# Kernel tuning notes

Measured on AMD Instinct MI355X. Metric: run time of the kernel, lower is better.

Reference implementation:

```python
import math
import jax, jax.numpy as jnp
from jax import lax

D_MODEL = 1024
BATCH = 16
SEQ = 2048
DEPTH = 2

GRID_W = 64
CTX_LEN = 256
N_SUB = 3
D_FF = 2816
EPS = 1e-6
ROPE_THETA = 10000.0
ROPE_DIM = 64
Q_BLOCK = 128
DA_HEADS = 4
DA_DH = 64
DA_DV = 2 * DA_DH
RET_HEADS = 4
RET_DK = 64
RET_DV = 128
RET_CHUNK = 128
GQA_HEADS = 8
GQA_KV = 2
GQA_DH = 64
N_BRANCH = 3
BRANCH_W = 512

PROJ_NAMES = ('a_q', 'a_k', 'a_v', 'b_q', 'b_k', 'b_v', 'b_g', 'c_q', 'c_k', 'c_v', 'gate')
PROJ_SIZES = (DA_HEADS * 2 * DA_DH, DA_HEADS * 2 * DA_DH, DA_HEADS * DA_DV,
              RET_HEADS * RET_DK, RET_HEADS * RET_DK, RET_HEADS * RET_DV, RET_HEADS * RET_DV,
              GQA_HEADS * GQA_DH, GQA_KV * GQA_DH, GQA_KV * GQA_DH, N_BRANCH * D_MODEL)
IN_COLS = sum(PROJ_SIZES)
KV_NAMES = ('a_k', 'a_v', 'b_k', 'b_v', 'c_k', 'c_v')


def rms_norm(x, g):
    xf = x.astype(jnp.float32)
    y = xf * lax.rsqrt(jnp.mean(xf * xf, axis=-1, keepdims=True) + EPS)
    return (y * g.astype(jnp.float32)).astype(x.dtype)


def axial_rope(n_tok, dim):
    rows = n_tok // GRID_W
    row = jnp.repeat(jnp.arange(rows, dtype=jnp.float32), GRID_W)
    col = jnp.tile(jnp.arange(GRID_W, dtype=jnp.float32), rows)
    n_freq = dim // 4
    inv = ROPE_THETA ** (-jnp.arange(n_freq, dtype=jnp.float32) / n_freq)
    ang = jnp.concatenate([row[:, None] * inv, col[:, None] * inv], axis=-1)
    return jnp.cos(ang), jnp.sin(ang)


def apply_rope(x, cos, sin):
    cos, sin = cos.astype(x.dtype), sin.astype(x.dtype)
    x1, x2 = jnp.split(x, 2, axis=-1)
    return jnp.concatenate([x1 * cos - x2 * sin, x1 * sin + x2 * cos], axis=-1)


def proj_spans():
    spans, lo = {}, 0
    for name, size in zip(PROJ_NAMES, PROJ_SIZES):
        spans[name] = (lo, lo + size)
        lo += size
    return spans


def project(y, w, names):
    spans = proj_spans()
    sel = [spans[nm] for nm in names]
    w_sel = w if names == PROJ_NAMES else jnp.concatenate([w[:, lo:hi] for lo, hi in sel], axis=1)
    p = y @ w_sel
    out, o = {}, 0
    for nm, (lo, hi) in zip(names, sel):
        out[nm] = p[..., o:o + hi - lo]
        o += hi - lo
    return out


def heads(t, n_heads, d):
    b, n, _ = t.shape
    return t.reshape(b, n, n_heads, d).transpose(0, 2, 1, 3)


def merge_heads(t):
    b, h, n, d = t.shape
    return t.transpose(0, 2, 1, 3).reshape(b, n, h * d)


def diff_heads(t):
    b, n, _ = t.shape
    return t.reshape(b, n, DA_HEADS, 2, DA_DH).transpose(0, 2, 3, 1, 4)


def gqa_q_heads(t):
    b, n, _ = t.shape
    return t.reshape(b, n, GQA_KV, GQA_HEADS // GQA_KV, GQA_DH).transpose(0, 2, 3, 1, 4)


def sweep_query_blocks(block_fn, q):
    *lead, n, d = q.shape
    nb = n // Q_BLOCK
    qb = jnp.moveaxis(q.reshape(*lead, nb, Q_BLOCK, d), -3, 0)
    ob = jnp.moveaxis(lax.map(block_fn, qb), 0, -3)
    return ob.reshape(*ob.shape[:-3], n, ob.shape[-1])


def diff_attention(q, k, v, lam):
    scale = DA_DH ** -0.5
    def block(qb):
        s = jnp.einsum('bhcqd,bhctd->bhcqt', qb, k).astype(jnp.float32) * scale
        p = jax.nn.softmax(s, axis=-1)
        a = p[:, :, 0] - lam * p[:, :, 1]
        return jnp.einsum('bhqt,bhtv->bhqv', a.astype(v.dtype), v)
    return sweep_query_blocks(block, q)


def gqa_attention(q, k, v):
    scale = GQA_DH ** -0.5
    def block(qb):
        s = jnp.einsum('bgrqd,bgtd->bgrqt', qb, k).astype(jnp.float32) * scale
        p = jax.nn.softmax(s, axis=-1)
        return jnp.einsum('bgrqt,bgtd->bgrqd', p.astype(v.dtype), v)
    return sweep_query_blocks(block, q)


def retention_chunks(q, k, v, log_gamma, state0):
    b, h, n, _ = q.shape
    dv = v.shape[-1]
    nc = n // RET_CHUNK
    pos = jnp.arange(RET_CHUNK, dtype=jnp.float32)
    rel = pos[:, None] - pos[None, :]
    intra = jnp.where(rel >= 0, jnp.exp(log_gamma[:, None, None] * jnp.maximum(rel, 0.0)), 0.0)
    q_dec = jnp.exp(log_gamma[:, None] * (pos + 1.0))[..., None]
    k_dec = jnp.exp(log_gamma[:, None] * (RET_CHUNK - 1.0 - pos))[..., None]
    s_dec = jnp.exp(log_gamma * RET_CHUNK)[:, None, None]

    def to_chunks(t):
        return jnp.moveaxis(t.astype(jnp.float32).reshape(b, h, nc, RET_CHUNK, t.shape[-1]), 2, 0)

    def step(state, qkv):
        qc, kc, vc = qkv
        att = jnp.einsum('bhid,bhjd->bhij', qc, kc) * intra
        o = jnp.einsum('bhij,bhjv->bhiv', att, vc) + jnp.einsum('bhid,bhdv->bhiv', qc * q_dec, state)
        state = state * s_dec + jnp.einsum('bhjd,bhjv->bhdv', kc * k_dec, vc)
        return state, o

    state, o = lax.scan(step, state0, (to_chunks(q), to_chunks(k), to_chunks(v)))
    return jnp.moveaxis(o, 0, 2).reshape(b, h, n, dv), state


def retention_state(k, v, log_gamma):
    n = k.shape[2]
    w = jnp.exp(log_gamma[:, None] * (n - 1.0 - jnp.arange(n, dtype=jnp.float32)))
    return jnp.einsum('bhjd,bhjv->bhdv', k.astype(jnp.float32) * w[..., None], v.astype(jnp.float32))


def sub_mod(mod, s):
    return mod[:, :, s, 0], mod[:, :, s, 1], mod[:, :, s, 2]


def ffn_sublayer(h, mod3, g_pre, g_post, w_i, w_o):
    shift, scale, gate = mod3
    y = rms_norm(h, g_pre) * (1 + scale) + shift
    a, u = jnp.split(y @ w_i, 2, axis=-1)
    y = (jax.nn.silu(a) * u) @ w_o
    return h + 0.5 * gate * rms_norm(y, g_post)


def merge_branches(outs, gate_pre, b_gate, w_branch, w_out):
    g = jax.nn.sigmoid((gate_pre + b_gate).reshape(*gate_pre.shape[:-1], N_BRANCH, D_MODEL))
    merged = sum(g[..., i, :] * (o @ w_branch[i]) for i, o in enumerate(outs))
    return merged @ w_out


def mixer_sublayer(h, hc, mod3, mod3_c, g_pre, g_post, w_in, b_gate, diff_lambda, diff_norm_g,
                   ret_logit, ret_norm_g, qk_norm_g, w_branch, w_out, lam_init, need_ctx):
    b, n, _ = h.shape
    shift, scale, gate = mod3
    cshift, cscale, cgate = mod3_c
    pl = project(rms_norm(h, g_pre) * (1 + scale) + shift, w_in, PROJ_NAMES)
    pc = project(rms_norm(hc, g_pre) * (1 + cscale) + cshift, w_in, PROJ_NAMES if need_ctx else KV_NAMES)
    cos, sin = axial_rope(n, ROPE_DIM)
    rope = lambda t: apply_rope(t, cos, sin)
    cat = lambda t_lat, t_ctx: jnp.concatenate([t_lat, t_ctx], axis=-2)
    flip = lambda t: t[:, :, ::-1]

    lq1, lk1, lq2, lk2 = diff_lambda.astype(jnp.float32)
    lam = jnp.exp(jnp.sum(lq1 * lk1)) - jnp.exp(jnp.sum(lq2 * lk2)) + lam_init
    ka_c, va_c = diff_heads(pc['a_k']), heads(pc['a_v'], DA_HEADS, DA_DV)
    diff_out = lambda o: merge_heads(rms_norm(o, diff_norm_g) * (1.0 - lam_init))
    oa = diff_out(diff_attention(rope(diff_heads(pl['a_q'])),
                                 cat(rope(diff_heads(pl['a_k'])), ka_c),
                                 cat(heads(pl['a_v'], DA_HEADS, DA_DV), va_c), lam))

    lg = jax.nn.log_sigmoid(ret_logit.astype(jnp.float32))
    kb_c, vb_c = heads(pc['b_k'], RET_HEADS, RET_DK), heads(pc['b_v'], RET_HEADS, RET_DV)
    if need_ctx:
        zero = jnp.zeros((b, RET_HEADS, RET_DK, RET_DV), jnp.float32)
        qb_c = heads(pc['b_q'], RET_HEADS, RET_DK) * RET_DK ** -0.5
        o_cf, s_f = retention_chunks(qb_c, kb_c, vb_c, lg[0], zero)
        o_cb, s_b = retention_chunks(flip(qb_c), flip(kb_c), flip(vb_c), lg[1], zero)
    else:
        s_f = retention_state(kb_c, vb_c, lg[0])
        s_b = retention_state(flip(kb_c), flip(vb_c), lg[1])
    qb = rope(heads(pl['b_q'], RET_HEADS, RET_DK)) * RET_DK ** -0.5
    kb = rope(heads(pl['b_k'], RET_HEADS, RET_DK))
    vb = heads(pl['b_v'], RET_HEADS, RET_DV)
    o_f, _ = retention_chunks(qb, kb, vb, lg[0], s_f)
    o_b, _ = retention_chunks(flip(qb), flip(kb), flip(vb), lg[1], s_b)
    ret_out = lambda o, g: merge_heads(rms_norm(o.astype(h.dtype), ret_norm_g)) * jax.nn.silu(g)
    ob = ret_out(o_f + flip(o_b), pl['b_g'])

    kc_c = rms_norm(heads(pc['c_k'], GQA_KV, GQA_DH), qk_norm_g[1])
    vc_c = heads(pc['c_v'], GQA_KV, GQA_DH)
    def gqa_out(o):
        bb, gg, rr, nn, dd = o.shape
        return o.transpose(0, 3, 1, 2, 4).reshape(bb, nn, gg * rr * dd)
    oc = gqa_out(gqa_attention(rope(rms_norm(gqa_q_heads(pl['c_q']), qk_norm_g[0])),
                               cat(rope(rms_norm(heads(pl['c_k'], GQA_KV, GQA_DH), qk_norm_g[1])), kc_c),
                               cat(heads(pl['c_v'], GQA_KV, GQA_DH), vc_c)))

    out = merge_branches((oa, ob, oc), pl['gate'], b_gate, w_branch, w_out)
    h = h + gate * rms_norm(out, g_post)
    if not need_ctx:
        return h, None

    oa_c = diff_out(diff_attention(diff_heads(pc['a_q']), ka_c, va_c, lam))
    ob_c = ret_out(o_cf + flip(o_cb), pc['b_g'])
    oc_c = gqa_out(gqa_attention(rms_norm(gqa_q_heads(pc['c_q']), qk_norm_g[0]), kc_c, vc_c))
    out_c = merge_branches((oa_c, ob_c, oc_c), pc['gate'], b_gate, w_branch, w_out)
    hc = hc + cgate * rms_norm(out_c, g_post)
    return h, hc


def setup_inputs(seed: int = 0) -> dict:
    key = jax.random.key(seed)
    ks = jax.random.split(key, 18)
    f32 = jnp.float32
    nrm = lambda k, shape, s: jax.random.normal(k, shape, f32) * s
    gamma0 = 1.0 - 2.0 ** (-5.0 - jnp.arange(RET_HEADS, dtype=f32))
    return {
        'x': nrm(ks[0], (BATCH, SEQ, D_MODEL), 1.0),
        'c': nrm(ks[1], (BATCH, D_MODEL), 1.0),
        'ctx': nrm(ks[2], (BATCH, CTX_LEN, D_MODEL), 1.0),
        'c_ctx': nrm(ks[3], (D_MODEL,), 1.0),
        'w_mod': nrm(ks[4], (DEPTH, D_MODEL, 3 * N_SUB * D_MODEL), 0.5 * D_MODEL ** -0.5),
        'b_mod': nrm(ks[5], (DEPTH, 3 * N_SUB * D_MODEL), 0.02),
        'norm_g': 1.0 + nrm(ks[6], (DEPTH, 2 * N_SUB, D_MODEL), 0.05),
        'w_ffn_in': nrm(ks[7], (DEPTH, 2, D_MODEL, 2 * D_FF), D_MODEL ** -0.5),
        'w_ffn_out': nrm(ks[8], (DEPTH, 2, D_FF, D_MODEL), D_FF ** -0.5),
        'w_in': nrm(ks[9], (DEPTH, D_MODEL, IN_COLS), D_MODEL ** -0.5),
        'b_gate': nrm(ks[10], (DEPTH, N_BRANCH * D_MODEL), 0.02),
        'diff_lambda': nrm(ks[11], (DEPTH, 4, DA_DH), 0.1),
        'diff_norm_g': 1.0 + nrm(ks[12], (DEPTH, DA_DV), 0.05),
        'ret_decay_logit': jnp.log(gamma0 / (1.0 - gamma0))[None, None, :] + nrm(ks[13], (DEPTH, 2, RET_HEADS), 0.1),
        'ret_norm_g': 1.0 + nrm(ks[14], (DEPTH, RET_DV), 0.05),
        'qk_norm_g': 1.0 + nrm(ks[15], (DEPTH, 2, GQA_DH), 0.05),
        'w_branch': nrm(ks[16], (DEPTH, N_BRANCH, BRANCH_W, D_MODEL), BRANCH_W ** -0.5),
        'w_out': nrm(ks[17], (DEPTH, D_MODEL, D_MODEL), D_MODEL ** -0.5),
# ... rest of the reference not shown
```

## Files before the change

### kernel.hip

```cpp
#include <hip/hip_runtime.h>
#include <hip/hip_cooperative_groups.h>
#include <cstdio>
#include <cstdint>
namespace cg = cooperative_groups;

#ifndef MK_PER_PHASE
#define MK_PER_PHASE 0
#endif

#define LAS __attribute__((address_space(3)))
typedef unsigned short bf16_t;
typedef short bf16x8 __attribute__((ext_vector_type(8)));
typedef short s16x4 __attribute__((ext_vector_type(4)));
typedef float f32x4 __attribute__((ext_vector_type(4)));
typedef float f32x2 __attribute__((ext_vector_type(2)));
typedef unsigned u32x4 __attribute__((ext_vector_type(4)));
typedef unsigned u32x2 __attribute__((ext_vector_type(2)));
typedef __bf16 bf16v2 __attribute__((ext_vector_type(2)));

constexpr int DM = 1024, NB = 16, SEQ = 2048, CTXL = 256, TPB = 2304, NT = NB * TPB, DFF = 2816, DEPTH = 2;
constexpr int QKVC = 3840, GATEC = 3072, INC = 6912, MODC = 9216;
constexpr float EPS = 1e-6f;
constexpr int NTHREADS = 512;
constexpr int LDS_BYTES = 131072;

constexpr size_t WS_P    = 0;
constexpr size_t WS_G8   = WS_P + (size_t)NT * QKVC * 2;
constexpr size_t WS_Y    = WS_G8 + (size_t)NT * GATEC;
constexpr size_t WS_HC   = WS_Y + (size_t)NT * DM * 2;
constexpr size_t WS_WFI  = WS_HC + (size_t)NB * CTXL * DM * 4;
constexpr size_t WS_WFO  = WS_WFI + (size_t)2 * DFF * DM * 2;
constexpr size_t WS_WMI  = WS_WFO + (size_t)DM * DFF * 2;
constexpr size_t WS_WMB  = WS_WMI + (size_t)INC * DM * 2;
constexpr size_t WS_WMO  = WS_WMB + (size_t)3 * DM * 512 * 2;
constexpr size_t WS_MOD  = WS_WMO + (size_t)DM * DM * 2;
constexpr size_t WS_ROPE = WS_MOD + (size_t)DEPTH * 17 * MODC * 4;
constexpr size_t WS_MISC = WS_ROPE + 64 * 16 * 8;
constexpr size_t WS_END  = WS_MISC + 1024;

struct Params {
    const float *x, *c, *ctx, *c_ctx, *w_mod, *b_mod, *norm_g, *w_ffn_in, *w_ffn_out, *w_in, *b_gate,
                *diff_lambda, *diff_norm_g, *ret_logit, *ret_norm_g, *qk_norm_g, *w_branch, *w_out;
    float* out; unsigned char* ws; int ph_lo, ph_hi;
};

__device__ __forceinline__ int opaque_tid() { int t = (int)threadIdx.x; asm volatile("" : "+v"(t)); return t; }
__device__ __forceinline__ int opaque_bid() { int t = (int)blockIdx.x; asm volatile("" : "+s"(t)); return t; }
__device__ __forceinline__ unsigned pk_bf16(float lo, float hi) { f32x2 v = {lo, hi}; bf16v2 r = __builtin_convertvector(v, bf16v2); return __builtin_bit_cast(unsigned, r); }
__device__ __forceinline__ float bf_lo(unsigned u) { return __uint_as_float(u << 16); }
__device__ __forceinline__ float bf_hi(unsigned u) { return __uint_as_float(u & 0xffff0000u); }
__device__ __forceinline__ float wave_sum(float v) {
    v += __shfl_xor(v, 32); v += __shfl_xor(v, 16); v += __shfl_xor(v, 8); v += __shfl_xor(v, 4); v += __shfl_xor(v, 2); v += __shfl_xor(v, 1); return v; }
__device__ __forceinline__ float fast_sigmoid(float a) { return __frcp_rn(1.0f + __expf(-a)); }
__device__ __forceinline__ float fast_silu(float a) { return a * fast_sigmoid(a); }

namespace pg8 {
constexpr int BM = 256, BK = 64, HALF = 128, HTB = HALF * BK * 2, STAGE_BYTES = 8 * HTB, NXCD = 8, WGM = 8;
__device__ __forceinline__ int lds_byte(int r, int c) { const int st = (r >> 4) * 2 + (c >> 5), rr = r & 15, cc = c & 31, ob = rr * 64 + cc * 2; return st * 1024 + (ob ^ (((ob >> 9) & 1) << 5)); }
__device__ __forceinline__ void stage_rc(int b, int& R, int& C) { const int st = b / 1024, sb = b % 1024, swz = sb ^ (((sb >> 9) & 1) << 5); R = (st >> 1) * 16 + swz / 64; C = (st & 1) * 32 + (swz % 64) / 2; }
__device__ __forceinline__ int perm32(int rho) { const int n = rho >> 4, i = rho & 15; return 8 * (i >> 2) + 4 * n + (i & 3); }

struct Unit { int pm, pn, br, pad; size_t aoff, boff; };
struct Gemm { const bf16_t* A; const bf16_t* Bt; int lda, ldb, K, pad; };

struct Order {
    int nM, nN, nwg, G, c, latent_only, reps, pad;
    size_t a_tile, b_tile, a_rep0, a_rep1, a_rep2, b_rep;
    __device__ __forceinline__ void init(int nM_, int nN_, int latent_only_, int reps_, int lda, int ldb, size_t ar1 = 0, size_t ar2 = 0, size_t brep = 0) {
// ... 72 lines not shown
                    for (int bj = 0; bj < 2; ++bj) { const f32x4 v0 = acc[ai][bj][m][0] + bv[bj][0], v1 = acc[ai][bj][m][1] + bv[bj][1];
                        unsigned q[8];
#pragma unroll
                        for (int j = 0; j < 4; ++j) { q[j] = (unsigned)__float2uint_rn(fast_sigmoid(v0[j]) * 255.0f); q[4 + j] = (unsigned)__float2uint_rn(fast_sigmoid(v1[j]) * 255.0f); }
                        u32x2 w; w.x = q[0] | (q[1] << 8) | (q[2] << 16) | (q[3] << 24); w.y = q[4] | (q[5] << 8) | (q[6] << 16) | (q[7] << 24);
                        *(u32x2*)(rowp + bj * HALF) = w; } }
        }
    }
};
struct EpiMerge {
    bf16_t* O; const unsigned char* G8;
    __device__ __forceinline__ void operator()(const f32x4 (&acc)[2][2][4][2], const Unit& u, int wr, int wc, int fr, int fq) const {
        const int row0 = u.pm * BM + wr * 64 + fr, col0 = u.pn * BM + wc * 32 + 8 * fq;
        const float s = 1.0f / 255.0f;
#pragma unroll
        for (int ai = 0; ai < 2; ++ai)
#pragma unroll
            for (int m = 0; m < 4; ++m) { const size_t r = (size_t)(row0 + ai * HALF + m * 16);
                bf16_t* rowp = O + r * DM + col0; const unsigned char* gp = G8 + r * GATEC + u.br * DM + col0;
#pragma unroll
                for (int bj = 0; bj < 2; ++bj) { const f32x4 v0 = acc[ai][bj][m][0], v1 = acc[ai][bj][m][1];
                    const u32x2 gq = *(const u32x2*)(gp + bj * HALF);
                    float o[8];
                    o[0] = v0[0] * (s * (float)(gq.x & 255u)); o[1] = v0[1] * (s * (float)((gq.x >> 8) & 255u)); o[2] = v0[2] * (s * (float)((gq.x >> 16) & 255u)); o[3] = v0[3] * (s * (float)(gq.x >> 24));
                    o[4] = v1[0] * (s * (float)(gq.y & 255u)); o[5] = v1[1] * (s * (float)((gq.y >> 8) & 255u)); o[6] = v1[2] * (s * (float)((gq.y >> 16) & 255u)); o[7] = v1[3] * (s * (float)(gq.y >> 24));
                    if (u.br > 0) { const u32x4 old = *(const u32x4*)(rowp + bj * HALF);
                        o[0] += bf_lo(old.x); o[1] += bf_hi(old.x); o[2] += bf_lo(old.y); o[3] += bf_hi(old.y); o[4] += bf_lo(old.z); o[5] += bf_hi(old.z); o[6] += bf_lo(old.w); o[7] += bf_hi(old.w); }
                    u32x4 w; w.x = pk_bf16(o[0], o[1]); w.y = pk_bf16(o[2], o[3]); w.z = pk_bf16(o[4], o[5]); w.w = pk_bf16(o[6], o[7]);
                    *(u32x4*)(rowp + bj * HALF) = w; } }
    }
};

template <class Epi>
__device__ __forceinline__ void gemm_phase(LAS unsigned char* lds, const Gemm g, const Order& S, const Epi& E) {
    const int tid = opaque_tid(), wid = __builtin_amdgcn_readfirstlane(tid >> 6), lane = tid & 63, wr = wid >> 2, wc = wid & 3, fr = lane & 15, fq = lane >> 4;
    const int K = g.K, nt = K / BK;
    unsigned voffA[2], voffB[2];
#pragma unroll
    for (int i = 0; i < 2; ++i) { int R, C; stage_rc(tid * 16 + i * 8192, R, C); const int Rb = (R & ~31) + perm32(R & 31);
        voffA[i] = (unsigned)(R * g.lda + C) * 2u; voffB[i] = (unsigned)(Rb * g.ldb + C) * 2u; }
    const size_t kstep = (size_t)(BK * 2);
    const size_t hstepA = (size_t)HALF * g.lda * 2, hstepB = (size_t)HALF * g.ldb * 2;
    const unsigned ldsw = (unsigned)wid * 1024u;
    const int aoff = lds_byte(wr * 64 + fr, fq * 8), boff = lds_byte(wc * 32 + fr, fq * 8);
// ... 141 lines not shown
    const int tid = opaque_tid();
    f32x2* rope = (f32x2*)(p.ws + WS_ROPE);
    for (int e = tid; e < 1024; e += NTHREADS) { const int pos = e >> 4, f = e & 15;
        const float inv = powf(10000.0f, -(float)f / 16.0f); const float ang = (float)pos * inv;
        double a = (double)ang * 0.15915494309189535; a -= floor(a); const float fr = (float)a;
        rope[e] = (f32x2){__builtin_amdgcn_cosf(fr), __builtin_amdgcn_sinf(fr)}; }
    float* misc = (float*)(p.ws + WS_MISC);
    if (tid < DEPTH) { const int l = tid; const float* dl = p.diff_lambda + l * 256; float s1 = 0.f, s2 = 0.f;
        for (int i = 0; i < 64; ++i) { s1 += dl[i] * dl[64 + i]; s2 += dl[128 + i] * dl[192 + i]; }
        const float lam_init = 0.8f - 0.6f * expf(-0.3f * (float)l);
        misc[l * 16 + 0] = expf(s1) - expf(s2) + lam_init; misc[l * 16 + 1] = lam_init; }
    if (tid >= 64 && tid < 64 + DEPTH * 8) { const int j = tid - 64, l = j >> 3, dh = j & 7;
        const float x = p.ret_logit[l * 8 + dh]; misc[l * 16 + 4 + dh] = -log1pf(expf(-x)) * 1.4426950408889634f; }
}

__device__ __forceinline__ void ephase_rows(const Params& p, bool first, int lp, int sp, float gs, const bf16_t* ysrc, int ln, int sn, bool latent_only) {
    const int tid = opaque_tid(); const int lane = tid & 63, w = tid >> 6;
    const float* mod = (const float*)(p.ws + WS_MOD);
    float* hc = (float*)(p.ws + WS_HC);
    bf16_t* Y = (bf16_t*)(p.ws + WS_Y);
    for (int t = blockIdx.x * 8 + w; t < NT; t += gridDim.x * 8) {
        const int b = t / TPB, n = t - b * TPB; const bool isctx = n >= SEQ;
        if (latent_only && isctx) continue;
        float* hp = isctx ? hc + (size_t)(b * CTXL + n - SEQ) * DM : p.out + (size_t)(b * SEQ + n) * DM;
        const float* hsrc = first ? (isctx ? p.ctx + (size_t)(b * CTXL + n - SEQ) * DM : p.x + (size_t)(b * SEQ + n) * DM) : hp;
        const int mrow = isctx ? 16 : b;
        f32x4 h[4];
#pragma unroll
        for (int i = 0; i < 4; ++i) h[i] = *(const f32x4*)(hsrc + i * 256 + lane * 4);
        if (!first) {
            const float* mp = mod + ((size_t)lp * 17 + mrow) * MODC + sp * 3072 + 2048;
            const float* gpost = p.norm_g + (size_t)(lp * 6 + 2 * sp + 1) * DM;
            f32x4 y[4]; float ss = 0.f;
#pragma unroll
            for (int i = 0; i < 4; ++i) { const u32x2 v = *(const u32x2*)(ysrc + (size_t)t * DM + i * 256 + lane * 4);
                y[i] = (f32x4){bf_lo(v.x), bf_hi(v.x), bf_lo(v.y), bf_hi(v.y)}; ss += y[i][0] * y[i][0] + y[i][1] * y[i][1] + y[i][2] * y[i][2] + y[i][3] * y[i][3]; }
            ss = wave_sum(ss); const float r = rsqrtf(ss * (1.0f / DM) + EPS);
#pragma unroll
            for (int i = 0; i < 4; ++i) { const f32x4 ga = *(const f32x4*)(mp + i * 256 + lane * 4), gp = *(const f32x4*)(gpost + i * 256 + lane * 4);
                h[i] += gs * ga * (y[i] * r * gp); }
        }
#pragma unroll
        for (int i = 0; i < 4; ++i) *(f32x4*)(hp + i * 256 + lane * 4) = h[i];
        if (sn >= 0) {
            float ss = 0.f;
#pragma unroll
            for (int i = 0; i < 4; ++i) ss += h[i][0] * h[i][0] + h[i][1] * h[i][1] + h[i][2] * h[i][2] + h[i][3] * h[i][3];
            ss = wave_sum(ss); const float r = rsqrtf(ss * (1.0f / DM) + EPS);
            const float* mp = mod + ((size_t)ln * 17 + mrow) * MODC + sn * 3072;
            const float* gpre = p.norm_g + (size_t)(ln * 6 + 2 * sn) * DM;
#pragma unroll
            for (int i = 0; i < 4; ++i) { const f32x4 sh = *(const f32x4*)(mp + i * 256 + lane * 4), sc = *(const f32x4*)(mp + 1024 + i * 256 + lane * 4), gp = *(const f32x4*)(gpre + i * 256 + lane * 4);
                const f32x4 o = h[i] * r * gp * (1.0f + sc) + sh;
                u32x2 wv; wv.x = pk_bf16(o[0], o[1]); wv.y = pk_bf16(o[2], o[3]);
                *(u32x2*)(Y + (size_t)t * DM + i * 256 + lane * 4) = wv; }
        }
    }
}

__device__ __forceinline__ void rope_phase(const Params& p, int l) {
    bf16_t* P = (bf16_t*)(p.ws + WS_P);
    const f32x2* rope = (const f32x2*)(p.ws + WS_ROPE);
    const long total = (long)NT * 136;
    const int tid = opaque_tid();
    for (long idx = (long)blockIdx.x * NTHREADS + tid; idx < total; idx += (long)gridDim.x * NTHREADS) {
        const int t = (int)(idx / 136), rem = (int)(idx - (long)t * 136), gi = rem >> 2, j = rem & 3;
        const int n = t % TPB; const bool isctx = n >= SEQ;
        int col;
        if (gi < 8) col = gi * 64; else if (gi < 16) col = 512 + (gi - 8) * 64; else if (gi < 20) col = 1536 + (gi - 16) * 64; else if (gi < 24) col = 1792 + (gi - 20) * 64;
        else if (gi < 32) col = 3072 + (gi - 24) * 64; else col = 3584 + (gi - 32) * 64;
        bf16_t* bp = P + (size_t)t * QKVC + col + j * 8;
        const u32x4 r1 = *(const u32x4*)bp, r2 = *(const u32x4*)(bp + 32);
        float x1[8] = {bf_lo(r1.x), bf_hi(r1.x), bf_lo(r1.y), bf_hi(r1.y), bf_lo(r1.z), bf_hi(r1.z), bf_lo(r1.w), bf_hi(r1.w)};
        float x2[8] = {bf_lo(r2.x), bf_hi(r2.x), bf_lo(r2.y), bf_hi(r2.y), bf_lo(r2.z), bf_hi(r2.z), bf_lo(r2.w), bf_hi(r2.w)};
        if (gi >= 24) {
            float ss = 0.f;
#pragma unroll
            for (int e = 0; e < 8; ++e) ss += x1[e] * x1[e] + x2[e] * x2[e];
            ss += __shfl_xor(ss, 1); ss += __shfl_xor(ss, 2);
            const float r = rsqrtf(ss * (1.0f / 64.0f) + EPS);
            const float* g = p.qk_norm_g + (size_t)(l * 2 + (gi >= 32 ? 1 : 0)) * 64 + j * 8;
#pragma unroll
            for (int e = 0; e < 8; ++e) { x1[e] *= r * g[e]; x2[e] *= r * g[32 + e]; }
        }
        if (!isctx) {
            const int pos = (j < 2) ? (n >> 6) : (n & 63);
            const f32x2* cs = rope + pos * 16 + (j & 1) * 8;
#pragma unroll
            for (int e = 0; e < 8; ++e) { const f32x2 v = cs[e]; const float a = x1[e], bq = x2[e]; x1[e] = a * v.x - bq * v.y; x2[e] = a * v.y + bq * v.x; }
        }
        if (gi >= 24 || !isctx) {
            u32x4 w1, w2;
            w1.x = pk_bf16(x1[0], x1[1]); w1.y = pk_bf16(x1[2], x1[3]); w1.z = pk_bf16(x1[4], x1[5]); w1.w = pk_bf16(x1[6], x1[7]);
            w2.x = pk_bf16(x2[0], x2[1]); w2.y = pk_bf16(x2[2], x2[3]); w2.z = pk_bf16(x2[4], x2[5]); w2.w = pk_bf16(x2[6], x2[7]);
            *(u32x4*)bp = w1; *(u32x4*)(bp + 32) = w2;
        }
    }
}

template <int KIND>
__device__ __forceinline__ void attn_item(unsigned char* lds, bf16_t* P, const Params& p, int l, int b, int head, int qb, int isctx) {
    constexpr int KW = (KIND == 0) ? 128 : 64, DV = (KIND == 2) ? 64 : 128, NDB = DV / 16;
    constexpr int KSTR = KW * 2 + 16, VSTR = DV * 2 + 32, KBYTES = 64 * KSTR, VBYTES = 64 * VSTR;
    constexpr int KCH = KW / 64, VCH = DV / 64;
    const int tid = opaque_tid(), lane = tid & 63, w = tid >> 6, lq = lane & 15, g = lane >> 4;
    const float* misc = (const float*)(p.ws + WS_MISC) + l * 16;
    const int comp = (KIND == 0) ? (w >> 2) : 0;
    const int qn0 = (KIND == 0) ? qb * 128 + (w & 3) * 32 : qb * 256 + w * 32;
    const size_t rowbase = (size_t)b * TPB + (isctx ? SEQ : 0);
    const int qcol = (KIND == 0) ? head * 128 + comp * 64 : (KIND == 1) ? 1536 + head * 64 : 3072 + head * 64;
    const int kcol = (KIND == 0) ? 512 + head * 128 : (KIND == 1) ? 1792 + head * 64 : 3584 + (head >> 2) * 64;
    const int vcol = (KIND == 0) ? 1024 + head * 128 : (KIND == 1) ? 2048 + head * 128 : 3712 + (head >> 2) * 64;
    const int kt0 = isctx ? 32 : 0, nkt = isctx ? 4 : 36;
    const size_t keyrow0 = (size_t)b * TPB + (size_t)kt0 * 64;

    bf16x8 qf[2][2];
// ... 103 lines not shown
        }
        if (t + 1 < nkt) ATT_STORE(buf ^ 1);
        __syncthreads();
    }
#undef ATT_LOAD
#undef ATT_STORE
    float linv[2] = {1.f, 1.f};
    if (KIND != 1) {
#pragma unroll
        for (int qs = 0; qs < 2; ++qs) { float lt = lrun[qs]; lt += __shfl_xor(lt, 16); lt += __shfl_xor(lt, 32); linv[qs] = 1.0f / lt; }
    }
    if (KIND == 2) {
#pragma unroll
        for (int qs = 0; qs < 2; ++qs) { bf16_t* op = P + (rowbase + qn0 + qs * 16 + lq) * QKVC + 3072 + head * 64 + 4 * g;
#pragma unroll
            for (int db = 0; db < NDB; ++db) { const f32x4 o = O[db][qs] * linv[qs]; u32x2 wv; wv.x = pk_bf16(o[0], o[1]); wv.y = pk_bf16(o[2], o[3]); *(u32x2*)(op + db * 16) = wv; } }
    } else if (KIND == 1) {
        const float* ng = p.ret_norm_g + l * 128;
#pragma unroll
        for (int qs = 0; qs < 2; ++qs) {
            float ss = 0.f;
#pragma unroll
            for (int db = 0; db < NDB; ++db) { const f32x4 o = O[db][qs]; ss += o[0] * o[0] + o[1] * o[1] + o[2] * o[2] + o[3] * o[3]; }
            ss += __shfl_xor(ss, 16); ss += __shfl_xor(ss, 32);
            const float rn = rsqrtf(ss * (1.0f / 128.0f) + EPS);
            bf16_t* op = P + (rowbase + qn0 + qs * 16 + lq) * QKVC + 2560 + head * 128 + 4 * g;
#pragma unroll
            for (int db = 0; db < NDB; ++db) { const u32x2 gv = *(const u32x2*)(op + db * 16); const f32x4 gn = *(const f32x4*)(ng + db * 16 + 4 * g);
                const f32x4 o = O[db][qs] * rn * gn;
                u32x2 wv; wv.x = pk_bf16(o[0] * fast_silu(bf_lo(gv.x)), o[1] * fast_silu(bf_hi(gv.x))); wv.y = pk_bf16(o[2] * fast_silu(bf_lo(gv.y)), o[3] * fast_silu(bf_hi(gv.y)));
                *(u32x2*)(op + db * 16) = wv; }
        }
    } else {
        float* X = (float*)lds;
        if (comp == 1) {
#pragma unroll
            for (int qs = 0; qs < 2; ++qs)
#pragma unroll
                for (int db = 0; db < NDB; ++db)
#pragma unroll
                    for (int r = 0; r < 4; ++r) X[(((w & 3) * 64) + (qs * NDB + db) * 4 + r) * 64 + lane] = O[db][qs][r] * linv[qs];
        }
        __syncthreads();
        if (comp == 0) {
            const float lam = misc[0], osc = 1.0f - misc[1];
            const float* ng = p.diff_norm_g + l * 128;
#pragma unroll
            for (int qs = 0; qs < 2; ++qs) {
                float ss = 0.f;
#pragma unroll
                for (int db = 0; db < NDB; ++db)
#pragma unroll
                    for (int r = 0; r < 4; ++r) { const float o = O[db][qs][r] * linv[qs] - lam * X[(((w & 3) * 64) + (qs * NDB + db) * 4 + r) * 64 + lane]; O[db][qs][r] = o; ss += o * o; }
                ss += __shfl_xor(ss, 16); ss += __shfl_xor(ss, 32);
                const float rn = rsqrtf(ss * (1.0f / 128.0f) + EPS) * osc;
                bf16_t* op = P + (rowbase + qn0 + qs * 16 + lq) * QKVC + head * 128 + 4 * g;
#pragma unroll
                for (int db = 0; db < NDB; ++db) { const f32x4 gn = *(const f32x4*)(ng + db * 16 + 4 * g); const f32x4 o = O[db][qs] * rn * gn;
                    u32x2 wv; wv.x = pk_bf16(o[0], o[1]); wv.y = pk_bf16(o[2], o[3]); *(u32x2*)(op + db * 16) = wv; }
            }
        }
        __syncthreads();
    }
}

__device__ __forceinline__ void attn_phase(const Params& p, unsigned char* lds, int l) {
    bf16_t* P = (bf16_t*)(p.ws + WS_P);
    const int G = (int)gridDim.x, bx = (int)blockIdx.x;
    const int vcu = (G % 8 == 0) ? (bx % 8) * (G / 8) + bx / 8 : bx;
    const bool last = (l == DEPTH - 1);
    const int nA = last ? 1024 : 1152, nB = last ? 512 : 576, nC = last ? 1024 : 1152;
    int idx = vcu;
    for (; idx < nA; idx += G) {
        const int ic = idx >= 1024, j = idx - 1024;
        attn_item<0>(lds, P, p, l, ic ? j >> 3 : idx >> 6, ic ? (j >> 1) & 3 : (idx >> 4) & 3, ic ? j & 1 : idx & 15, ic);
    }
    for (; idx < nA + nB; idx += G) {
        const int j = idx - nA;
        const int ic = j >= 512, jj = j - 512;
        attn_item<1>(lds, P, p, l, ic ? jj >> 2 : j >> 5, ic ? jj & 3 : (j >> 3) & 3, ic ? 0 : j & 7, ic);
    }
    for (; idx < nA + nB + nC; idx += G) {
        const int j = idx - nA - nB;
        const int ic = j >= 1024, jj = j - 1024;
        attn_item<2>(lds, P, p, l, ic ? jj >> 3 : j >> 6, ic ? jj & 7 : (j >> 3) & 7, ic ? 0 : j & 7, ic);
    }
}

constexpr int NPH = 2 + 12 * DEPTH;

__device__ __forceinline__ void run_phase(const Params& p, unsigned char* lds, int ph) {
    float* lf = (float*)lds;
    LAS unsigned char* ldsl = (LAS unsigned char*)lds;
    bf16_t* P = (bf16_t*)(p.ws + WS_P);
    bf16_t* Y = (bf16_t*)(p.ws + WS_Y);
    unsigned char* G8 = p.ws + WS_G8;
#ifndef PHMASK
#define PHMASK 0xffff
#endif
    if (ph == 0 && (PHMASK & 1)) {
        const int total = 288 + 1 + CONV_FFN_TILES + CONV_MIX_TILES;
        for (int it = blockIdx.x; it < total; it += gridDim.x) {
            if (it < 288) mod_item(p, lf, it);
            else if (it == 288) misc_item(p);
            else if (it < 289 + CONV_FFN_TILES) conv_ffn(p, lf, 0, 0, it - 289);
            else conv_mix(p, lf, 0, it - 289 - CONV_FFN_TILES);
        }
        return;
    }
    if (ph == 0) return;
    if (ph == 1) { if (PHMASK & 2) ephase_rows(p, true, 0, 0, 0.f, Y, 0, 0, false); return; }
    const int l = (ph - 2) / 12, k = (ph - 2) % 12;
    const bool last = (l == DEPTH - 1);
    switch (k) {
    case 0: case 9: if (PHMASK & 4) {
        const int lat = (k == 9 && last) ? 1 : 0;
        pg8::Gemm g{Y, (const bf16_t*)(p.ws + WS_WFI), DM, DM, DM, 0};
        pg8::Order S; S.init(lat ? 128 : 144, 22, lat, 1, DM, DM);
        pg8::EpiSwiglu E{P};
        pg8::gemm_phase<pg8::EpiSwiglu>(ldsl, g, S, E);
    } break;
    case 1: case 7: case 10: if (PHMASK & 8) {
        const int lat = (k != 1 && last) ? 1 : 0;
        pg8::Gemm g; pg8::EpiPlain E;
        if (k == 7) { g = pg8::Gemm{Y, (const bf16_t*)(p.ws + WS_WMO), DM, DM, DM, 0}; E = pg8::EpiPlain{P, DM}; }
        else { g = pg8::Gemm{P, (const bf16_t*)(p.ws + WS_WFO), DFF, DFF, DFF, 0}; E = pg8::EpiPlain{Y, DM}; }
        pg8::Order S; S.init(lat ? 128 : 144, 4, lat, 1, g.lda, g.ldb);
        pg8::gemm_phase<pg8::EpiPlain>(ldsl, g, S, E);
    } break;
    case 2: case 8: case 11: if (PHMASK & 2) {
        if (k == 2) { for (int it = blockIdx.x; it < CONV_FFN_TILES; it += gridDim.x) conv_ffn(p, lf, l, 1, it); }
        else if (k == 8) { if (!last) for (int it = blockIdx.x; it < CONV_MIX_TILES; it += gridDim.x) conv_mix(p, lf, l + 1, it); }
        else { if (!last) for (int it = blockIdx.x; it < CONV_FFN_TILES; it += gridDim.x) conv_ffn(p, lf, l + 1, 0, it); }
        if (k == 2) ephase_rows(p, false, l, 0, 0.5f, Y, l, 1, false);
        else if (k == 8) ephase_rows(p, false, l, 1, 1.0f, P, l, 2, last);
        else ephase_rows(p, false, l, 2, 0.5f, Y, last ? l : l + 1, last ? -1 : 0, last);
    } break;
    case 3: if (PHMASK & 16) {
        pg8::Gemm g{Y, (const bf16_t*)(p.ws + WS_WMI), DM, DM, DM, 0};
        pg8::Order S; S.init(144, 27, 0, 1, DM, DM);
        pg8::EpiQkvGate E{P, G8, p.b_gate + (size_t)l * GATEC};
        pg8::gemm_phase<pg8::EpiQkvGate>(ldsl, g, S, E);
    } break;
    case 4: if (PHMASK & 32) rope_phase(p, l); break;
    case 5: if (PHMASK & 64) attn_phase(p, lds, l); break;
    case 6: if (PHMASK & 128) {
        const int lat = last ? 1 : 0;
        pg8::Gemm g{P, (const bf16_t*)(p.ws + WS_WMB), QKVC, 512, 512, 0};
        pg8::Order S; S.init(lat ? 128 : 144, 4, lat, 3, QKVC, 512, 2560 * 2, 3072 * 2, (size_t)DM * 512 * 2);
        pg8::EpiMerge E{Y, G8};
        pg8::gemm_phase<pg8::EpiMerge>(ldsl, g, S, E);
    } break;
    }
}

__global__ void __launch_bounds__(NTHREADS) mk_fwd(Params p) {
    extern __shared__ __attribute__((aligned(16))) unsigned char lds[];
    for (int ph = p.ph_lo; ph < p.ph_hi; ++ph) {
        run_phase(p, lds, ph);
        if (ph + 1 < p.ph_hi) cg::this_grid().sync();
    }
}

extern "C" void kernel_launch(void* const* d_in, const int* in_sizes, int n_in, void* d_out, int out_size, void* d_ws, size_t ws_size, hipStream_t stream) {
    static int grid = 0;
    if (grid == 0) {
        if (ws_size < WS_END) { fprintf(stderr, "kernel_launch: workspace too small: %zu < %zu\n", ws_size, (size_t)WS_END); grid = -1; return; }
        int dev = 0, cus = 0, per_cu = 0;
        hipGetDevice(&dev);
        hipDeviceGetAttribute(&cus, hipDeviceAttributeMultiprocessorCount, dev);
        if (hipFuncSetAttribute((const void*)mk_fwd, hipFuncAttributeMaxDynamicSharedMemorySize, LDS_BYTES) != hipSuccess) { fprintf(stderr, "kernel_launch: hipFuncSetAttribute failed\n"); grid = -1; return; }
        if (hipOccupancyMaxActiveBlocksPerMultiprocessor(&per_cu, (const void*)mk_fwd, NTHREADS, LDS_BYTES) != hipSuccess || per_cu < 1) { fprintf(stderr, "kernel_launch: occupancy query gave %d\n", per_cu); per_cu = 1; }
        (void)hipGetLastError();
        grid = cus * 1;
        if (grid <= 0) grid = 256;
    }
    if (grid < 0) return;
    Params p{};
    p.x = (const float*)d_in[0]; p.c = (const float*)d_in[1]; p.ctx = (const float*)d_in[2]; p.c_ctx = (const float*)d_in[3];
    p.w_mod = (const float*)d_in[4]; p.b_mod = (const float*)d_in[5]; p.norm_g = (const float*)d_in[6]; p.w_ffn_in = (const float*)d_in[7];
    p.w_ffn_out = (const float*)d_in[8]; p.w_in = (const float*)d_in[9]; p.b_gate = (const float*)d_in[10]; p.diff_lambda = (const float*)d_in[11];
    p.diff_norm_g = (const float*)d_in[12]; p.ret_logit = (const float*)d_in[13]; p.ret_norm_g = (const float*)d_in[14]; p.qk_norm_g = (const float*)d_in[15];
    p.w_branch = (const float*)d_in[16]; p.w_out = (const float*)d_in[17];
    p.out = (float*)d_out; p.ws = (unsigned char*)d_ws;
#if MK_PER_PHASE
    for (int ph = 0; ph < NPH; ++ph) {
        p.ph_lo = ph; p.ph_hi = ph + 1;
        hipLaunchKernelGGL(mk_fwd, dim3(grid), dim3(NTHREADS), LDS_BYTES, stream, p);
    }
#else
    p.ph_lo = 0; p.ph_hi = NPH;
    void* args[] = {&p};
    hipError_t e = hipLaunchCooperativeKernel((const void*)mk_fwd, dim3(grid), dim3(NTHREADS), args, LDS_BYTES, stream);
    if (e != hipSuccess) fprintf(stderr, "cooperative launch failed: %s (grid %d)\n", hipGetErrorString(e), grid);
#endif
}
```

Baseline: 7.703 ms.

## Replace grid sync with hierarchical per-XCD atomic barrier; prefetch merge epilogue loads

Replaces cooperative-groups grid sync between phases (after the first) with a two-level barrier: blocks arrive on per-XCD counters, and the last block of each XCD joins a top-level counter, so far fewer atomics cross XCDs. Barrier words are zeroed with a memset before each launch. The merge epilogue now loads all gate bytes and old outputs up front, so several memory loads can be in flight at once. The sigmoid now uses raw exp2/rcp builtins. It also adds an off-by-default probe path that repeats phases with writes suppressed, used for timing. The risks are correctness of the hand-made barrier, its timeout fallback, and an extra memset launch.

Result: faster. 6.982 ms (-9.4%).

```diff
diff --git a/kernel.hip b/kernel.hip
--- a/kernel.hip
+++ b/kernel.hip
@@ -4,6 +4,9 @@
 #include <cstdint>
 namespace cg = cooperative_groups;
 
+#ifndef PROBE_DUP
+#define PROBE_DUP 0
+#endif
 #ifndef MK_PER_PHASE
 #define MK_PER_PHASE 0
 #endif
@@ -22,7 +25,8 @@
 constexpr int QKVC = 3840, GATEC = 3072, INC = 6912, MODC = 9216;
 constexpr float EPS = 1e-6f;
 constexpr int NTHREADS = 512;
-constexpr int LDS_BYTES = 131072;
+constexpr int LDS_MAIN = 131072;
+constexpr int LDS_BYTES = LDS_MAIN + 16;
 
 constexpr size_t WS_P    = 0;
 constexpr size_t WS_G8   = WS_P + (size_t)NT * QKVC * 2;
@@ -36,12 +40,13 @@
 constexpr size_t WS_MOD  = WS_WMO + (size_t)DM * DM * 2;
 constexpr size_t WS_ROPE = WS_MOD + (size_t)DEPTH * 17 * MODC * 4;
 constexpr size_t WS_MISC = WS_ROPE + 64 * 16 * 8;
-constexpr size_t WS_END  = WS_MISC + 1024;
+constexpr size_t WS_BAR  = WS_MISC + 1024;
+constexpr size_t WS_END  = WS_BAR + 16384;
 
 struct Params {
     const float *x, *c, *ctx, *c_ctx, *w_mod, *b_mod, *norm_g, *w_ffn_in, *w_ffn_out, *w_in, *b_gate,
                 *diff_lambda, *diff_norm_g, *ret_logit, *ret_norm_g, *qk_norm_g, *w_branch, *w_out;
-    float* out; unsigned char* ws; int ph_lo, ph_hi;
+    float* out; unsigned char* ws; int ph_lo, ph_hi, probe, pad;
 };
 
 __device__ __forceinline__ int opaque_tid() { int t = (int)threadIdx.x; asm volatile("" : "+v"(t)); return t; }
@@ -51,7 +56,7 @@
 __device__ __forceinline__ float bf_hi(unsigned u) { return __uint_as_float(u & 0xffff0000u); }
 __device__ __forceinline__ float wave_sum(float v) {
     v += __shfl_xor(v, 32); v += __shfl_xor(v, 16); v += __shfl_xor(v, 8); v += __shfl_xor(v, 4); v += __shfl_xor(v, 2); v += __shfl_xor(v, 1); return v; }
-__device__ __forceinline__ float fast_sigmoid(float a) { return __frcp_rn(1.0f + __expf(-a)); }
+__device__ __forceinline__ float fast_sigmoid(float a) { return __builtin_amdgcn_rcpf(1.0f + __builtin_amdgcn_exp2f(a * -1.4426950408889634f)); }
 __device__ __forceinline__ float fast_silu(float a) { return a * fast_sigmoid(a); }
 
 namespace pg8 {
@@ -154,20 +159,35 @@
         const int row0 = u.pm * BM + wr * 64 + fr, col0 = u.pn * BM + wc * 32 + 8 * fq;
         const float s = 1.0f / 255.0f;
 #pragma unroll
-        for (int ai = 0; ai < 2; ++ai)
+        for (int ai = 0; ai < 2; ++ai) {
+            u32x2 gq[4][2]; u32x4 old[4][2];
 #pragma unroll
             for (int m = 0; m < 4; ++m) { const size_t r = (size_t)(row0 + ai * HALF + m * 16);
-                bf16_t* rowp = O + r * DM + col0; const unsigned char* gp = G8 + r * GATEC + u.br * DM + col0;
-#pragma unroll
-                for (int bj = 0; bj < 2; ++bj) { const f32x4 v0 = acc[ai][bj][m][0], v1 = acc[ai][bj][m][1];
-                    const u32x2 gq = *(const u32x2*)(gp + bj * HALF);
+#pragma unroll
+                for (int bj = 0; bj < 2; ++bj) gq[m][bj] = *(const u32x2*)(G8 + r * GATEC + u.br * DM + col0 + bj * HALF); }
+            if (u.br > 0) {
+#pragma unroll
+                for (int m = 0; m < 4; ++m) { const size_t r = (size_t)(row0 + ai * HALF + m * 16);
+#pragma unroll
+                    for (int bj = 0; bj < 2; ++bj) old[m][bj] = *(const u32x4*)(O + r * DM + col0 + bj * HALF); }
+            } else {
+#pragma unroll
+                for (int m = 0; m < 4; ++m)
+#pragma unroll
+                    for (int bj = 0; bj < 2; ++bj) old[m][bj] = (u32x4){0u, 0u, 0u, 0u};
+            }
+#pragma unroll
+            for (int m = 0; m < 4; ++m) { const size_t r = (size_t)(row0 + ai * HALF + m * 16);
+#pragma unroll
+                for (int bj = 0; bj < 2; ++bj) { const f32x4 v0 = acc[ai][bj][m][0], v1 = acc[ai][bj][m][1]; const u32x2 g = gq[m][bj]; const u32x4 od = old[m][bj];
                     float o[8];
-                    o[0] = v0[0] * (s * (float)(gq.x & 255u)); o[1] = v0[1] * (s * (float)((gq.x >> 8) & 255u)); o[2] = v0[2] * (s * (float)((gq.x >> 16) & 255u)); o[3] = v0[3] * (s * (float)(gq.x >> 24));
-                    o[4] = v1[0] * (s * (float)(gq.y & 255u)); o[5] = v1[1] * (s * (float)((gq.y >> 8) & 255u)); o[6] = v1[2] * (s * (float)((gq.y >> 16) & 255u)); o[7] = v1[3] * (s * (float)(gq.y >> 24));
-                    if (u.br > 0) { const u32x4 old = *(const u32x4*)(rowp + bj * HALF);
-                        o[0] += bf_lo(old.x); o[1] += bf_hi(old.x); o[2] += bf_lo(old.y); o[3] += bf_hi(old.y); o[4] += bf_lo(old.z); o[5] += bf_hi(old.z); o[6] += bf_lo(old.w); o[7] += bf_hi(old.w); }
+                    o[0] = v0[0] * (s * (float)(g.x & 255u)) + bf_lo(od.x); o[1] = v0[1] * (s * (float)((g.x >> 8) & 255u)) + bf_hi(od.x);
+                    o[2] = v0[2] * (s * (float)((g.x >> 16) & 255u)) + bf_lo(od.y); o[3] = v0[3] * (s * (float)(g.x >> 24)) + bf_hi(od.y);
+                    o[4] = v1[0] * (s * (float)(g.y & 255u)) + bf_lo(od.z); o[5] = v1[1] * (s * (float)((g.y >> 8) & 255u)) + bf_hi(od.z);
+                    o[6] = v1[2] * (s * (float)((g.y >> 16) & 255u)) + bf_lo(od.w); o[7] = v1[3] * (s * (float)(g.y >> 24)) + bf_hi(od.w);
                     u32x4 w; w.x = pk_bf16(o[0], o[1]); w.y = pk_bf16(o[2], o[3]); w.z = pk_bf16(o[4], o[5]); w.w = pk_bf16(o[6], o[7]);
-                    *(u32x4*)(rowp + bj * HALF) = w; } }
+                    *(u32x4*)(O + r * DM + col0 + bj * HALF) = w; } }
+        }
     }
 };
 
@@ -339,7 +359,7 @@
         const float x = p.ret_logit[l * 8 + dh]; misc[l * 16 + 4 + dh] = -log1pf(expf(-x)) * 1.4426950408889634f; }
 }
 
-__device__ __forceinline__ void ephase_rows(const Params& p, bool first, int lp, int sp, float gs, const bf16_t* ysrc, int ln, int sn, bool latent_only) {
+__device__ __forceinline__ void ephase_rows(const Params& p, bool first, int lp, int sp, float gs, const bf16_t* ysrc, int ln, int sn, bool latent_only, int dummy) {
     const int tid = opaque_tid(); const int lane = tid & 63, w = tid >> 6;
     const float* mod = (const float*)(p.ws + WS_MOD);
     float* hc = (float*)(p.ws + WS_HC);
@@ -366,7 +386,7 @@
                 h[i] += gs * ga * (y[i] * r * gp); }
         }
 #pragma unroll
-        for (int i = 0; i < 4; ++i) *(f32x4*)(hp + i * 256 + lane * 4) = h[i];
+        for (int i = 0; i < 4; ++i) if (!dummy) *(f32x4*)(hp + i * 256 + lane * 4) = h[i];
         if (sn >= 0) {
             float ss = 0.f;
 #pragma unroll
@@ -378,12 +398,12 @@
             for (int i = 0; i < 4; ++i) { const f32x4 sh = *(const f32x4*)(mp + i * 256 + lane * 4), sc = *(const f32x4*)(mp + 1024 + i * 256 + lane * 4), gp = *(const f32x4*)(gpre + i * 256 + lane * 4);
                 const f32x4 o = h[i] * r * gp * (1.0f + sc) + sh;
                 u32x2 wv; wv.x = pk_bf16(o[0], o[1]); wv.y = pk_bf16(o[2], o[3]);
-                *(u32x2*)(Y + (size_t)t * DM + i * 256 + lane * 4) = wv; }
-        }
-    }
-}
-
-__device__ __forceinline__ void rope_phase(const Params& p, int l) {
+                if (!dummy) *(u32x2*)(Y + (size_t)t * DM + i * 256 + lane * 4) = wv; }
+        }
+    }
+}
+
+__device__ __forceinline__ void rope_phase(const Params& p, int l, int dummy) {
     bf16_t* P = (bf16_t*)(p.ws + WS_P);
     const f32x2* rope = (const f32x2*)(p.ws + WS_ROPE);
     const long total = (long)NT * 136;
@@ -414,7 +434,7 @@
 #pragma unroll
             for (int e = 0; e < 8; ++e) { const f32x2 v = cs[e]; const float a = x1[e], bq = x2[e]; x1[e] = a * v.x - bq * v.y; x2[e] = a * v.y + bq * v.x; }
         }
-        if (gi >= 24 || !isctx) {
+        if ((gi >= 24 || !isctx) && !dummy) {
             u32x4 w1, w2;
             w1.x = pk_bf16(x1[0], x1[1]); w1.y = pk_bf16(x1[2], x1[3]); w1.z = pk_bf16(x1[4], x1[5]); w1.w = pk_bf16(x1[6], x1[7]);
             w2.x = pk_bf16(x2[0], x2[1]); w2.y = pk_bf16(x2[2], x2[3]); w2.z = pk_bf16(x2[4], x2[5]); w2.w = pk_bf16(x2[6], x2[7]);
@@ -424,7 +444,7 @@
 }
 
 template <int KIND>
-__device__ __forceinline__ void attn_item(unsigned char* lds, bf16_t* P, const Params& p, int l, int b, int head, int qb, int isctx) {
+__device__ __forceinline__ void attn_item(unsigned char* lds, bf16_t* P, const Params& p, int l, int b, int head, int qb, int isctx, int dummy) {
     constexpr int KW = (KIND == 0) ? 128 : 64, DV = (KIND == 2) ? 64 : 128, NDB = DV / 16;
     constexpr int KSTR = KW * 2 + 16, VSTR = DV * 2 + 32, KBYTES = 64 * KSTR, VBYTES = 64 * VSTR;
     constexpr int KCH = KW / 64, VCH = DV / 64;
@@ -558,7 +578,7 @@
 #pragma unroll
         for (int qs = 0; qs < 2; ++qs) { bf16_t* op = P + (rowbase + qn0 + qs * 16 + lq) * QKVC + 3072 + head * 64 + 4 * g;
 #pragma unroll
-            for (int db = 0; db < NDB; ++db) { const f32x4 o = O[db][qs] * linv[qs]; u32x2 wv; wv.x = pk_bf16(o[0], o[1]); wv.y = pk_bf16(o[2], o[3]); *(u32x2*)(op + db * 16) = wv; } }
+            for (int db = 0; db < NDB; ++db) { const f32x4 o = O[db][qs] * linv[qs]; u32x2 wv; wv.x = pk_bf16(o[0], o[1]); wv.y = pk_bf16(o[2], o[3]); if (!dummy) *(u32x2*)(op + db * 16) = wv; } }
     } else if (KIND == 1) {
         const float* ng = p.ret_norm_g + l * 128;
 #pragma unroll
@@ -573,7 +593,7 @@
             for (int db = 0; db < NDB; ++db) { const u32x2 gv = *(const u32x2*)(op + db * 16); const f32x4 gn = *(const f32x4*)(ng + db * 16 + 4 * g);
                 const f32x4 o = O[db][qs] * rn * gn;
                 u32x2 wv; wv.x = pk_bf16(o[0] * fast_silu(bf_lo(gv.x)), o[1] * fast_silu(bf_hi(gv.x))); wv.y = pk_bf16(o[2] * fast_silu(bf_lo(gv.y)), o[3] * fast_silu(bf_hi(gv.y)));
-                *(u32x2*)(op + db * 16) = wv; }
+                if (!dummy) *(u32x2*)(op + db * 16) = wv; }
         }
     } else {
         float* X = (float*)lds;
@@ -601,14 +621,14 @@
                 bf16_t* op = P + (rowbase + qn0 + qs * 16 + lq) * QKVC + head * 128 + 4 * g;
 #pragma unroll
                 for (int db = 0; db < NDB; ++db) { const f32x4 gn = *(const f32x4*)(ng + db * 16 + 4 * g); const f32x4 o = O[db][qs] * rn * gn;
-                    u32x2 wv; wv.x = pk_bf16(o[0], o[1]); wv.y = pk_bf16(o[2], o[3]); *(u32x2*)(op + db * 16) = wv; }
+                    u32x2 wv; wv.x = pk_bf16(o[0], o[1]); wv.y = pk_bf16(o[2], o[3]); if (!dummy) *(u32x2*)(op + db * 16) = wv; }
             }
         }
         __syncthreads();
     }
 }
 
-__device__ __forceinline__ void attn_phase(const Params& p, unsigned char* lds, int l) {
+__device__ __forceinline__ void attn_phase(const Params& p, unsigned char* lds, int l, int dummy) {
     bf16_t* P = (bf16_t*)(p.ws + WS_P);
     const int G = (int)gridDim.x, bx = (int)blockIdx.x;
     const int vcu = (G % 8 == 0) ? (bx % 8) * (G / 8) + bx / 8 : bx;
@@ -617,23 +637,84 @@
     int idx = vcu;
     for (; idx < nA; idx += G) {
         const int ic = idx >= 1024, j = idx - 1024;
-        attn_item<0>(lds, P, p, l, ic ? j >> 3 : idx >> 6, ic ? (j >> 1) & 3 : (idx >> 4) & 3, ic ? j & 1 : idx & 15, ic);
+        attn_item<0>(lds, P, p, l, ic ? j >> 3 : idx >> 6, ic ? (j >> 1) & 3 : (idx >> 4) & 3, ic ? j & 1 : idx & 15, ic, dummy);
     }
     for (; idx < nA + nB; idx += G) {
         const int j = idx - nA;
         const int ic = j >= 512, jj = j - 512;
-        attn_item<1>(lds, P, p, l, ic ? jj >> 2 : j >> 5, ic ? jj & 3 : (j >> 3) & 3, ic ? 0 : j & 7, ic);
+        attn_item<1>(lds, P, p, l, ic ? jj >> 2 : j >> 5, ic ? jj & 3 : (j >> 3) & 3, ic ? 0 : j & 7, ic, dummy);
     }
     for (; idx < nA + nB + nC; idx += G) {
         const int j = idx - nA - nB;
         const int ic = j >= 1024, jj = j - 1024;
-        attn_item<2>(lds, P, p, l, ic ? jj >> 3 : j >> 6, ic ? jj & 7 : (j >> 3) & 7, ic ? 0 : j & 7, ic);
-    }
+        attn_item<2>(lds, P, p, l, ic ? jj >> 3 : j >> 6, ic ? jj & 7 : (j >> 3) & 7, ic ? 0 : j & 7, ic, dummy);
+    }
+}
+
+#define XB_TMO      128
+#define XB_XCNT(j)  (256  + 64 * (j))
+#define XB_XSUB(j)  (1280 + 64 * (j))
+#define XB_XGEN(j)  (2304 + 64 * (j))
+#define XB_TOP      3328
+#define XB_TOPGEN   3392
+#define XCD_BAR_WORDS 3456
+#define XB_SPIN_CAP (1u << 18)
+__device__ __forceinline__ unsigned xb_ld(unsigned* p)              { return __hip_atomic_load(p, __ATOMIC_RELAXED, __HIP_MEMORY_SCOPE_AGENT); }
+__device__ __forceinline__ unsigned xb_add(unsigned* p, unsigned v) { return __hip_atomic_fetch_add(p, v, __ATOMIC_RELAXED, __HIP_MEMORY_SCOPE_AGENT); }
+__device__ __forceinline__ unsigned xb_xcc_id() { return (unsigned)__builtin_amdgcn_s_getreg((3 << 11) | 20) & 0xFu; }
+#define XB_SPIN(cond, bar) do { unsigned _sp = 0; while (cond) { __builtin_amdgcn_s_sleep(1); \
+    if ((++_sp & 255u) == 0u) { if (xb_ld(&(bar)[XB_TMO])) break; if (_sp > XB_SPIN_CAP) { atomicAdd(&(bar)[XB_TMO], 1u); break; } } } } while (0)
+struct XcdBarrier { unsigned* bar; unsigned x; volatile LAS unsigned* st; };
+__device__ __forceinline__ XcdBarrier xcd_barrier_post(unsigned* bar, volatile LAS unsigned* st) {
+    XcdBarrier b; b.bar = bar; b.x = xb_xcc_id(); b.st = st;
+    if (threadIdx.x == 0) (void)xb_add(&bar[XB_XCNT(b.x)], 1u);
+    return b;
+}
+__device__ __forceinline__ void xcd_barrier_complete(unsigned* bar, unsigned x, unsigned& nloc, unsigned& nx) {
+    const unsigned G = gridDim.x * gridDim.y * gridDim.z;
+    unsigned sum, cnt, mine, sp = 0u;
+    for (;;) {
+        sum = 0u; cnt = 0u; mine = 0u;
+#pragma unroll
+        for (unsigned j = 0; j < 16; ++j) { const unsigned c = xb_ld(&bar[XB_XCNT(j)]); sum += c; cnt += (c > 0u) ? 1u : 0u; mine = (j == x) ? c : mine; }
+        if (sum == G) break;
+        __builtin_amdgcn_s_sleep(1);
+        if ((++sp & 255u) == 0u) { if (xb_ld(&bar[XB_TMO])) break; if (sp > XB_SPIN_CAP) { atomicAdd(&bar[XB_TMO], 1u); break; } }
+    }
+    nloc = mine > 0u ? mine : 1u; nx = cnt > 0u ? cnt : 1u;
+}
+__device__ __forceinline__ void xcd_barrier(const XcdBarrier& b) {
+    asm volatile("s_waitcnt vmcnt(0)" ::: "memory");
+    __syncthreads();
+    if (threadIdx.x == 0) {
+        unsigned* bar = b.bar;
+        __builtin_amdgcn_s_waitcnt(0);
+        unsigned nloc = b.st[0], nx = b.st[1];
+        if (nloc == 0u) { xcd_barrier_complete(bar, b.x, nloc, nx); b.st[0] = nloc; b.st[1] = nx; }
+        const unsigned old = xb_add(&bar[XB_XSUB(b.x)], 1u);
+        const unsigned gen = old / nloc;
+        if (old + 1u == (gen + 1u) * nloc) {
+            __builtin_amdgcn_fence(__ATOMIC_RELEASE, "agent");
+            asm volatile("s_waitcnt vmcnt(0)" ::: "memory");
+            const unsigned og = xb_add(&bar[XB_TOP], 1u);
+            const unsigned tg = og / nx;
+            if (og + 1u == (tg + 1u) * nx) xb_add(&bar[XB_TOPGEN], 1u);
+            else XB_SPIN(xb_ld(&bar[XB_TOPGEN]) == tg, bar);
+            __builtin_amdgcn_fence(__ATOMIC_ACQUIRE, "agent");
+            xb_add(&bar[XB_XGEN(b.x)], 1u);
+            asm volatile("s_waitcnt vmcnt(0)" ::: "memory");
+        } else {
+            XB_SPIN(xb_ld(&bar[XB_XGEN(b.x)]) == gen, bar);
+            __builtin_amdgcn_fence(__ATOMIC_ACQUIRE, "agent");
+            asm volatile("s_waitcnt vmcnt(0)" ::: "memory");
+        }
+    }
+    __syncthreads();
 }
 
 constexpr int NPH = 2 + 12 * DEPTH;
 
-__device__ __forceinline__ void run_phase(const Params& p, unsigned char* lds, int ph) {
+__device__ __forceinline__ void run_phase(const Params& p, unsigned char* lds, int ph, int dummy) {
     float* lf = (float*)lds;
     LAS unsigned char* ldsl = (LAS unsigned char*)lds;
     bf16_t* P = (bf16_t*)(p.ws + WS_P);
@@ -653,7 +734,7 @@
         return;
     }
     if (ph == 0) return;
-    if (ph == 1) { if (PHMASK & 2) ephase_rows(p, true, 0, 0, 0.f, Y, 0, 0, false); return; }
+    if (ph == 1) { if (PHMASK & 2) ephase_rows(p, true, 0, 0, 0.f, Y, 0, 0, false, dummy); return; }
     const int l = (ph - 2) / 12, k = (ph - 2) % 12;
     const bool last = (l == DEPTH - 1);
     switch (k) {
@@ -676,9 +757,9 @@
         if (k == 2) { for (int it = blockIdx.x; it < CONV_FFN_TILES; it += gridDim.x) conv_ffn(p, lf, l, 1, it); }
         else if (k == 8) { if (!last) for (int it = blockIdx.x; it < CONV_MIX_TILES; it += gridDim.x) conv_mix(p, lf, l + 1, it); }
         else { if (!last) for (int it = blockIdx.x; it < CONV_FFN_TILES; it += gridDim.x) conv_ffn(p, lf, l + 1, 0, it); }
-        if (k == 2) ephase_rows(p, false, l, 0, 0.5f, Y, l, 1, false);
-        else if (k == 8) ephase_rows(p, false, l, 1, 1.0f, P, l, 2, last);
-        else ephase_rows(p, false, l, 2, 0.5f, Y, last ? l : l + 1, last ? -1 : 0, last);
+        if (k == 2) ephase_rows(p, false, l, 0, 0.5f, Y, l, 1, false, dummy);
+        else if (k == 8) ephase_rows(p, false, l, 1, 1.0f, P, l, 2, last, dummy);
+        else ephase_rows(p, false, l, 2, 0.5f, Y, last ? l : l + 1, last ? -1 : 0, last, dummy);
     } break;
     case 3: if (PHMASK & 16) {
         pg8::Gemm g{Y, (const bf16_t*)(p.ws + WS_WMI), DM, DM, DM, 0};
@@ -686,8 +767,8 @@
         pg8::EpiQkvGate E{P, G8, p.b_gate + (size_t)l * GATEC};
         pg8::gemm_phase<pg8::EpiQkvGate>(ldsl, g, S, E);
     } break;
-    case 4: if (PHMASK & 32) rope_phase(p, l); break;
-    case 5: if (PHMASK & 64) attn_phase(p, lds, l); break;
+    case 4: if (PHMASK & 32) rope_phase(p, l, dummy); break;
+    case 5: if (PHMASK & 64) attn_phase(p, lds, l, dummy); break;
     case 6: if (PHMASK & 128) {
         const int lat = last ? 1 : 0;
         pg8::Gemm g{P, (const bf16_t*)(p.ws + WS_WMB), QKVC, 512, 512, 0};
@@ -700,9 +781,27 @@
 
 __global__ void __launch_bounds__(NTHREADS) mk_fwd(Params p) {
     extern __shared__ __attribute__((aligned(16))) unsigned char lds[];
+    volatile LAS unsigned* st = (volatile LAS unsigned*)((LAS unsigned char*)lds + LDS_MAIN);
+    const bool multi = (p.ph_hi - p.ph_lo) > 1;
+    XcdBarrier bar; bar.bar = (unsigned*)(p.ws + WS_BAR); bar.x = 0; bar.st = st;
+    if (multi) {
+        if (threadIdx.x < 4) st[threadIdx.x] = 0u;
+        __syncthreads();
+        bar = xcd_barrier_post((unsigned*)(p.ws + WS_BAR), st);
+    }
     for (int ph = p.ph_lo; ph < p.ph_hi; ++ph) {
-        run_phase(p, lds, ph);
-        if (ph + 1 < p.ph_hi) cg::this_grid().sync();
+        int nrep = 1;
+        if (PROBE_DUP) {
+            const int k = ph < 2 ? -1 : (ph - 2) % 12;
+            const int kind = ph == 0 ? 1 : (ph == 1 || k == 2 || k == 8 || k == 11) ? 2 : (k == 0 || k == 9) ? 4 : (k == 1 || k == 7 || k == 10) ? 8 : k == 3 ? 16 : k == 4 ? 32 : k == 5 ? 64 : 128;
+            if ((PROBE_DUP & kind) && p.probe) nrep = 2;
+        }
+        for (int rep = 0; rep < nrep; ++rep) run_phase(p, lds, ph, rep + 1 < nrep ? 1 : 0);
+        if (ph + 1 < p.ph_hi) {
+            if (ph == p.ph_lo) cg::this_grid().sync();
+            else xcd_barrier(bar);
+            if ((PROBE_DUP & 256) && p.probe) xcd_barrier(bar);
+        }
     }
 }
 
@@ -726,7 +825,7 @@
     p.w_ffn_out = (const float*)d_in[8]; p.w_in = (const float*)d_in[9]; p.b_gate = (const float*)d_in[10]; p.diff_lambda = (const float*)d_in[11];
     p.diff_norm_g = (const float*)d_in[12]; p.ret_logit = (const float*)d_in[13]; p.ret_norm_g = (const float*)d_in[14]; p.qk_norm_g = (const float*)d_in[15];
     p.w_branch = (const float*)d_in[16]; p.w_out = (const float*)d_in[17];
-    p.out = (float*)d_out; p.ws = (unsigned char*)d_ws;
+    p.out = (float*)d_out; p.ws = (unsigned char*)d_ws; p.probe = PROBE_DUP ? 1 : 0;
 #if MK_PER_PHASE
     for (int ph = 0; ph < NPH; ++ph) {
         p.ph_lo = ph; p.ph_hi = ph + 1;
@@ -734,6 +833,7 @@
     }
 #else
     p.ph_lo = 0; p.ph_hi = NPH;
+    if (hipMemsetAsync((char*)d_ws + WS_BAR, 0, 16384, stream) != hipSuccess) { fprintf(stderr, "kernel_launch: memset of barrier words failed\n"); return; }
     void* args[] = {&p};
     hipError_t e = hipLaunchCooperativeKernel((const void*)mk_fwd, dim3(grid), dim3(NTHREADS), args, LDS_BYTES, stream);
     if (e != hipSuccess) fprintf(stderr, "cooperative launch failed: %s (grid %d)\n", hipGetErrorString(e), grid);
```
